# Performance work log

Hardware: AMD Instinct MI355X
Metric: run time of the kernel (lower is better)

The kernel has to match this reference:

```python
import math
import jax, jax.numpy as jnp
from jax import lax

D_MODEL = 2048
BATCH = 4
SEQ = 2048
DEPTH = 4
DEC_BATCH = 128
DEC_SEQ = 1

N_MIXERS = 2
N_SG_LAYERS = (DEPTH + 1) // 2
N_SSM_LAYERS = DEPTH // 2
MIX_WIDTH = D_MODEL
XA_HEADS = 4
XA_HEAD_DIM = D_MODEL // 16
XA_WIDTH = XA_HEADS * XA_HEAD_DIM
N_MEM = 256
TOK_WIDTH = MIX_WIDTH - XA_WIDTH
CHUNK = 128
SG_WIDTH = TOK_WIDTH
SG_GROUP_DIM = 128
SG_GROUPS = SG_WIDTH // SG_GROUP_DIM
SSM_WIDTH = TOK_WIDTH
SSM_GROUP_DIM = 16
SSM_GROUPS = SSM_WIDTH // SSM_GROUP_DIM
SSM_STATE = 64
DT_MIN = 1e-3
DT_MAX = 1e-1
D_FF = ((8 * D_MODEL // 3 + 127) // 128) * 128
CONV_W = 3
EPS = 1e-6


def rmsnorm(x, g):
    x32 = x.astype(jnp.float32)
    y = x32 * lax.rsqrt(jnp.mean(x32 * x32, axis=-1, keepdims=True) + EPS)
    return y.astype(x.dtype) * g


def mem_kv(mem, g, w):
    k, v = jnp.split(rmsnorm(mem, g) @ w, 2, axis=-1)
    b, m = mem.shape[0], mem.shape[1]
    return (k.reshape(b, m, XA_HEADS, XA_HEAD_DIM), v.reshape(b, m, XA_HEADS, XA_HEAD_DIM))


def cross_attend(q, k, v):
    b, l = q.shape[0], q.shape[1]
    qh = q.reshape(b, l, XA_HEADS, XA_HEAD_DIM)
    s = jnp.einsum('blhd,bmhd->bhlm', qh, k).astype(jnp.float32) * (XA_HEAD_DIM ** -0.5)
    p = jax.nn.softmax(s, axis=-1).astype(v.dtype)
    o = jnp.einsum('bhlm,bmhd->blhd', p, v)
    return o.reshape(b, l, XA_WIDTH)


def spatial_gate(v, w_s, b_s):
    b, l, w = v.shape
    pad = (-l) % CHUNK
    vp = jnp.pad(v, ((0, 0), (0, pad), (0, 0)))
    n = vp.shape[1] // CHUNK
    vc = vp.reshape(b, n, CHUNK, SG_GROUPS, SG_GROUP_DIM)
    mask = jnp.tril(jnp.ones((CHUNK, CHUNK), dtype=bool))
    wm = jnp.where(mask, w_s, 0)
    s = jnp.einsum('gts,bnsgd->bntgd', wm, vc) + b_s.T[:, :, None]
    return s.reshape(b, n * CHUNK, w)[:, :l]


def sg_mixer(h, w_in, w_out, g_v, w_s, b_s, mk, mv):
    z = h @ w_in
    uv, q = z[..., :2 * SG_WIDTH], z[..., 2 * SG_WIDTH:]
    u, v = jnp.split(jax.nn.gelu(uv), 2, axis=-1)
    v = rmsnorm(v, g_v)
    tok = u * spatial_gate(v, w_s, b_s)
    out = jnp.concatenate([tok, cross_attend(q, mk, mv)], axis=-1) @ w_out
    return out, v


def s5_scan(u, s_re, s_im, lam_re, lam_im, log_dt, b_re, b_im, c_re, c_im, d):
    f = jnp.float32
    dtype = u.dtype
    bsz, l = u.shape[0], u.shape[1]
    lam_re, lam_im = lam_re.astype(f), lam_im.astype(f)
    dt = jnp.exp(log_dt.astype(f))[:, None]
    ar, ai = lam_re * dt, lam_im * dt
    mag = jnp.exp(ar)
    lb_re, lb_im = mag * jnp.cos(ai), mag * jnp.sin(ai)
    nr, ni = lb_re - 1.0, lb_im
    den = lam_re * lam_re + lam_im * lam_im
    k_re = (nr * lam_re + ni * lam_im) / den
    k_im = (ni * lam_re - nr * lam_im) / den
    ug = u.astype(f).reshape(bsz, l, SSM_GROUPS, SSM_GROUP_DIM)
    bu_re = jnp.einsum('blhc,hpc->blhp', ug, b_re.astype(f))
    bu_im = jnp.einsum('blhc,hpc->blhp', ug, b_im.astype(f))
    x_re = k_re * bu_re - k_im * bu_im
    x_im = k_re * bu_im + k_im * bu_re
    a_re = jnp.broadcast_to(lb_re, x_re.shape)
    a_im = jnp.broadcast_to(lb_im, x_im.shape)

    def combine(e1, e2):
        a1r, a1i, b1r, b1i = e1
        a2r, a2i, b2r, b2i = e2
        return (a2r * a1r - a2i * a1i, a2r * a1i + a2i * a1r,
                a2r * b1r - a2i * b1i + b2r, a2r * b1i + a2i * b1r + b2i)

    _, _, h_re, h_im = lax.associative_scan(combine, (a_re, a_im, x_re, x_im), axis=1)
    steps = jnp.arange(1, l + 1, dtype=f)[:, None, None]
    pmag = jnp.exp(ar * steps)
    p_re, p_im = pmag * jnp.cos(ai * steps), pmag * jnp.sin(ai * steps)
    s0r, s0i = s_re.astype(f)[:, None], s_im.astype(f)[:, None]
    h_re = h_re + p_re * s0r - p_im * s0i
    h_im = h_im + p_re * s0i + p_im * s0r
    y = (jnp.einsum('blhp,hcp->blhc', h_re, c_re.astype(f))
         - jnp.einsum('blhp,hcp->blhc', h_im, c_im.astype(f)))
    y = y.reshape(bsz, l, SSM_WIDTH) + d.astype(f) * u.astype(f)
    return y.astype(dtype), h_re[:, -1].astype(s_re.dtype), h_im[:, -1].astype(s_im.dtype)


def ssm_mixer(h, w_in, w_out, lam_re, lam_im, log_dt, b_re, b_im, c_re, c_im, d,
              w_glu, b_glu, mk, mv, s_re, s_im):
    z = h @ w_in
    u, q = z[..., :SSM_WIDTH], z[..., SSM_WIDTH:]
    y, n_re, n_im = s5_scan(u, s_re, s_im, lam_re, lam_im, log_dt, b_re, b_im, c_re, c_im, d)
    y = jax.nn.gelu(y)
    y = y * jax.nn.sigmoid(y @ w_glu + b_glu)
    out = jnp.concatenate([y, cross_attend(q, mk, mv)], axis=-1) @ w_out
    return out, n_re, n_im


def conv_ffn(h, w_up, conv_w, conv_b, w_down, prev):
    a, g = jnp.split(h @ w_up, 2, axis=-1)
    l = a.shape[1]
    full = jnp.concatenate([prev.astype(a.dtype), a], axis=1)
    c = conv_b
    for j in range(CONV_W):
        c = c + conv_w[j] * full[:, j:j + l]
    y = jax.nn.silu(c) * g
    return y @ w_down, full[:, l:]


def trunk(x, mem_k, mem_v, ssm_re, ssm_im, conv_prev, p):
    sg_v, s_re, s_im, conv_new = [], [], [], []
    for i in range(DEPTH):
        j = i // N_MIXERS
        h = rmsnorm(x, p['g_mix'][i])
        if i % N_MIXERS == 0:
            out, v = sg_mixer(h, p['sg_w_in'][j], p['sg_w_out'][j], p['sg_g_v'][j],
                              p['sg_w_s'][j], p['sg_b_s'][j], mem_k[i], mem_v[i])
            sg_v.append(v)
        else:
            out, r, im = ssm_mixer(h, p['ssm_w_in'][j], p['ssm_w_out'][j], p['ssm_lam_re'][j],
                                   p['ssm_lam_im'][j], p['ssm_log_dt'][j], p['ssm_b_re'][j],
                                   p['ssm_b_im'][j], p['ssm_c_re'][j], p['ssm_c_im'][j],
                                   p['ssm_d'][j], p['ssm_w_glu'][j], p['ssm_b_glu'][j],
                                   mem_k[i], mem_v[i], ssm_re[j], ssm_im[j])
            s_re.append(r)
            s_im.append(im)
        x = x + out
        h = rmsnorm(x, p['g_ffn'][i])
        out, c = conv_ffn(h, p['ffn_w_up'][i], p['ffn_conv_w'][i], p['ffn_conv_b'][i],
                          p['ffn_w_down'][i], conv_prev[i])
        conv_new.append(c)
        x = x + out
    return (rmsnorm(x, p['g_final']), jnp.stack(sg_v), jnp.stack(s_re), jnp.stack(s_im),
            jnp.stack(conv_new))


def setup_inputs(seed: int = 0) -> dict:
    key = jax.random.key(seed)
    ks = iter(jax.random.split(key, 48))
    f = jnp.float32

    def nrm(shape, scale):
        return jax.random.normal(next(ks), shape, f) * scale

    def gain(shape):
        return 1.0 + nrm(shape, 0.01)

    lam_im = (jnp.broadcast_to(jnp.pi * jnp.arange(SSM_STATE, dtype=f), (N_SSM_LAYERS, SSM_GROUPS, SSM_STATE))
              + nrm((N_SSM_LAYERS, SSM_GROUPS, SSM_STATE), 0.01))
    return {
        'x_prompt': nrm((BATCH, SEQ, D_MODEL), 1.0),
        'x_sample': nrm((DEC_BATCH, DEC_SEQ, D_MODEL), 1.0),
        'mem_prompt': nrm((BATCH, N_MEM, D_MODEL), 1.0),
        'cache_mem_k': nrm((DEPTH, DEC_BATCH, N_MEM, XA_HEADS, XA_HEAD_DIM), 1.0),
        'cache_mem_v': nrm((DEPTH, DEC_BATCH, N_MEM, XA_HEADS, XA_HEAD_DIM), 1.0),
        'state_ssm_re': nrm((N_SSM_LAYERS, DEC_BATCH, SSM_GROUPS, SSM_STATE), 0.1),
        'state_ssm_im': nrm((N_SSM_LAYERS, DEC_BATCH, SSM_GROUPS, SSM_STATE), 0.1),
        'state_conv': nrm((DEPTH, DEC_BATCH, CONV_W - 1, D_FF), 1.0),
        'g_mix': gain((DEPTH, D_MODEL)),
        'g_ffn': gain((DEPTH, D_MODEL)),
        'g_mem': gain((DEPTH, D_MODEL)),
        'g_final': gain((D_MODEL,)),
        'w_mem_kv': nrm((DEPTH, D_MODEL, 2 * XA_WIDTH), D_MODEL ** -0.5),
        'sg_w_in': nrm((N_SG_LAYERS, D_MODEL, 2 * SG_WIDTH + XA_WIDTH), D_MODEL ** -0.5),
        'sg_w_out': nrm((N_SG_LAYERS, SG_WIDTH + XA_WIDTH, D_MODEL), (SG_WIDTH + XA_WIDTH) ** -0.5),
        'sg_g_v': gain((N_SG_LAYERS, SG_WIDTH)),
        'sg_w_s': nrm((N_SG_LAYERS, SG_GROUPS, CHUNK, CHUNK), CHUNK ** -0.5),
        'sg_b_s': gain((N_SG_LAYERS, SG_GROUPS, CHUNK)),
        'ssm_w_in': nrm((N_SSM_LAYERS, D_MODEL, SSM_WIDTH + XA_WIDTH), D_MODEL ** -0.5),
        'ssm_w_out': nrm((N_SSM_LAYERS, SSM_WIDTH + XA_WIDTH, D_MODEL), (SSM_WIDTH + XA_WIDTH) ** -0.5),
        'ssm_lam_re': -0.5 + nrm((N_SSM_LAYERS, SSM_GROUPS, SSM_STATE), 0.01),
        'ssm_lam_im': lam_im,
        'ssm_log_dt': jax.random.uniform(next(ks), (N_SSM_LAYERS, SSM_GROUPS), f,
                                         math.log(DT_MIN), math.log(DT_MAX)),
        'ssm_b_re': nrm((N_SSM_LAYERS, SSM_GROUPS, SSM_STATE, SSM_GROUP_DIM), (2 * SSM_GROUP_DIM) ** -0.5),
        'ssm_b_im': nrm((N_SSM_LAYERS, SSM_GROUPS, SSM_STATE, SSM_GROUP_DIM), (2 * SSM_GROUP_DIM) ** -0.5),
        'ssm_c_re': nrm((N_SSM_LAYERS, SSM_GROUPS, SSM_GROUP_DIM, SSM_STATE), SSM_STATE ** -0.5),
        'ssm_c_im': nrm((N_SSM_LAYERS, SSM_GROUPS, SSM_GROUP_DIM, SSM_STATE), SSM_STATE ** -0.5),
        'ssm_d': nrm((N_SSM_LAYERS, SSM_WIDTH), 1.0),
        'ssm_w_glu': nrm((N_SSM_LAYERS, SSM_WIDTH, SSM_WIDTH), SSM_WIDTH ** -0.5),
        'ssm_b_glu': nrm((N_SSM_LAYERS, SSM_WIDTH), 0.01),
        'ffn_w_up': nrm((DEPTH, D_MODEL, 2 * D_FF), D_MODEL ** -0.5),
        'ffn_conv_w': nrm((DEPTH, CONV_W, D_FF), CONV_W ** -0.5),
        'ffn_conv_b': nrm((DEPTH, D_FF), 0.01),
        'ffn_w_down': nrm((DEPTH, D_FF, D_MODEL), D_FF ** -0.5),
    }


def reference(x_prompt, x_sample, mem_prompt, cache_mem_k, cache_mem_v, state_ssm_re, state_ssm_im,
              state_conv, g_mix, g_ffn, g_mem, g_final, w_mem_kv, sg_w_in, sg_w_out, sg_g_v, sg_w_s,
              sg_b_s, ssm_w_in, ssm_w_out, ssm_lam_re, ssm_lam_im, ssm_log_dt, ssm_b_re, ssm_b_im,
              ssm_c_re, ssm_c_im, ssm_d, ssm_w_glu, ssm_b_glu, ffn_w_up, ffn_conv_w, ffn_conv_b,
              ffn_w_down):
    p = {'g_mix': g_mix, 'g_ffn': g_ffn, 'g_final': g_final,
         'sg_w_in': sg_w_in, 'sg_w_out': sg_w_out, 'sg_g_v': sg_g_v, 'sg_w_s': sg_w_s, 'sg_b_s': sg_b_s,
         'ssm_w_in': ssm_w_in, 'ssm_w_out': ssm_w_out, 'ssm_lam_re': ssm_lam_re, 'ssm_lam_im': ssm_lam_im,
# ... rest of the reference not shown
```

## Files before the change

### kernel.hip

```cpp
#include <hip/hip_runtime.h>
#include <cstdio>
#include <cstdint>
namespace pg8 {
#define PG8_LAS __attribute__((address_space(3)))
typedef unsigned short bf16_t;
typedef short bf16x8 __attribute__((ext_vector_type(8)));
typedef float f32x4 __attribute__((ext_vector_type(4)));
typedef unsigned u32x4 __attribute__((ext_vector_type(4)));
constexpr int BM = 256, BK = 64, HALF = 128, HTB = HALF * BK * 2  , STAGE_BYTES = 8 * HTB, NXCD = 8, WGM = 8;

__host__ __device__ __forceinline__ int lds_byte(int r, int c) { const int st = (r >> 4) * 2 + (c >> 5), rr = r & 15, cc = c & 31, ob = rr * 64 + cc * 2; return st * 1024 + (ob ^ (((ob >> 9) & 1) << 5)); }
__host__ __device__ __forceinline__ void stage_rc(int b, int& R, int& C) { const int st = b / 1024, sb = b % 1024, swz = sb ^ (((sb >> 9) & 1) << 5); R = (st >> 1) * 16 + swz / 64; C = (st & 1) * 32 + (swz % 64) / 2; }
__host__ __device__ __forceinline__ int perm32(int rho) { const int n = rho >> 4, i = rho & 15; return 8 * (i >> 2) + 4 * n + (i & 3); }

struct Unit { int pm, pn; };
struct Gemm { const bf16_t* A; const bf16_t* Bt; int M, N, K; };

struct StaticOrder {
    int nM, nN, nwg, G, c;
    __host__ __device__ void init(int M, int N, int G_, int c_) { nM = M / BM; nN = N / BM; nwg = nM * nN; G = G_; c = c_; }
    __host__ __device__ bool next(int i, Unit& u) const {
        const long L = (long)i * G + c; if (L >= nwg) return false;
        int wgid = (int)L; { const int q = nwg / NXCD, r = nwg % NXCD, xcd = wgid % NXCD, off = wgid / NXCD; wgid = (xcd < r ? xcd * (q + 1) : r * (q + 1) + (xcd - r) * q) + off; }
        const int nig = WGM * nN, gid = wgid / nig, fm = gid * WGM, gsz = (nM - fm) < WGM ? (nM - fm) : WGM;
// ... 269 lines not shown
    return v;
}
__device__ __forceinline__ void fadd_atomic(ssq_t* p, float v) { atomicAdd(p, ss_fix(v)); }
__device__ __forceinline__ f32x4 gelu4(f32x4 v) { return (f32x4){gelu_t(v[0]), gelu_t(v[1]), gelu_t(v[2]), gelu_t(v[3])}; }
__device__ __forceinline__ v4u pack8(f32x4 a, f32x4 b) { v4u w; w.x = pk2(a[0], a[1]); w.y = pk2(a[2], a[3]); w.z = pk2(b[0], b[1]); w.w = pk2(b[2], b[3]); return w; }
__device__ __forceinline__ float dot4(f32x4 a) { return (a[0] * a[0] + a[1] * a[1]) + (a[2] * a[2] + a[3] * a[3]); }

typedef const f32x4 (&AccRef)[2][2][4][2];
struct EpiSgIn {
    static constexpr bool PERM = true, AFTER_DRAIN = false;
    const ssq_t* ss; bf16* zu; bf16* zv; bf16* q; ssq_t* ssv;
    __device__ __forceinline__ void operator()(AccRef acc, const pg8::Unit& u, int wr, int wc, int fr, int fq) const {
        const int row0 = u.pm * 256 + wr * 64 + fr, colt = u.pn * 256 + wc * 32 + 8 * fq;
        const int kind = u.pn < 6 ? 0 : (u.pn < 12 ? 1 : 2);
#pragma unroll
        for (int ai = 0; ai < 2; ++ai)
#pragma unroll
            for (int m = 0; m < 4; ++m) {
                const int r = row0 + ai * 128 + m * 16; const float rs = rstd_of(ss[r], 1.f / 2048.f); float sq = 0.f;
#pragma unroll
                for (int bj = 0; bj < 2; ++bj) {
                    f32x4 v0 = acc[ai][bj][m][0] * rs, v1 = acc[ai][bj][m][1] * rs; const int c = colt + bj * 128;
                    if (kind < 2) { v0 = gelu4(v0); v1 = gelu4(v1); }
                    if (kind == 1) sq += dot4(v0) + dot4(v1);
                    bf16* dst = kind == 0 ? zu + (size_t)r * TOKW + c : (kind == 1 ? zv + (size_t)r * TOKW + (c - TOKW) : q + (size_t)r * XAW + (c - 2 * TOKW));
                    *(v4u*)dst = pack8(v0, v1);
                }
                if (kind == 1) { sq += __shfl_xor(sq, 16); sq += __shfl_xor(sq, 32); if (fq == 0) fadd_atomic(ssv + r, sq); }
                asm volatile("" ::: "memory");
            }
    }
};
struct EpiRes {
    static constexpr bool PERM = false, AFTER_DRAIN = false;
    float* xres; bf16* xb; ssq_t* ssn;
    __device__ __forceinline__ void operator()(AccRef acc, const pg8::Unit& u, int wr, int wc, int fr, int fq) const {
        const int row0 = u.pm * 256 + wr * 64 + fr, col0 = u.pn * 256 + wc * 32 + 4 * fq;
#pragma unroll
        for (int ai = 0; ai < 2; ++ai)
#pragma unroll
            for (int m = 0; m < 4; ++m) {
                const int r = row0 + ai * 128 + m * 16; float sq = 0.f;
                float* xp = xres + (size_t)r * D + col0; bf16* bp = xb + (size_t)r * D + col0;
#pragma unroll
                for (int bj = 0; bj < 2; ++bj)
#pragma unroll
                    for (int n = 0; n < 2; ++n) { const int off = bj * 128 + n * 16; const f32x4 o = *(const f32x4*)(xp + off) + acc[ai][bj][m][n]; *(f32x4*)(xp + off) = o; sq += dot4(o);
                        v2u w; w.x = pk2(o[0], o[1]); w.y = pk2(o[2], o[3]); *(v2u*)(bp + off) = w; }
                sq += __shfl_xor(sq, 16); sq += __shfl_xor(sq, 32); if (fq == 0) fadd_atomic(ssn + r, sq);
                asm volatile("" ::: "memory");
            }
    }
};
__device__ __forceinline__ float dpp_f(float old, float src, const int ctrl_sel) {
    const int o = __builtin_bit_cast(int, old), v = __builtin_bit_cast(int, src); int r;
    if (ctrl_sel == 0) r = __builtin_amdgcn_update_dpp(o, v, 0x111, 0xf, 0xf, false);
    else if (ctrl_sel == 1) r = __builtin_amdgcn_update_dpp(o, v, 0x112, 0xf, 0xf, false);
    else if (ctrl_sel == 2) r = __builtin_amdgcn_update_dpp(o, v, 0x121, 0xf, 0xf, false);
    else r = __builtin_amdgcn_update_dpp(o, v, 0x122, 0xf, 0xf, false);
    return __builtin_bit_cast(float, r);
}
struct EpiUp {
    static constexpr bool PERM = true, AFTER_DRAIN = false;
    const ssq_t* ss; bf16* yf; float* out; const float* stc; const float* cw; const float* cb; float* fxa; float* fxg; LAS float* halo; int layer;
    __device__ __forceinline__ void operator()(AccRef acc, const pg8::Unit& u, int wr, int wc, int fr, int fq) const {
        const int row0 = u.pm * 256 + wr * 64 + fr, cl = wc * 32 + 8 * fq, c0 = u.pn * 128 + cl;
        float rs[2][4];
#pragma unroll
        for (int ai = 0; ai < 2; ++ai)
#pragma unroll
            for (int m = 0; m < 4; ++m) rs[ai][m] = rstd_of(ss[row0 + ai * 128 + m * 16], 1.f / 2048.f);
        const bool sample = (u.pm == MP / 256);
        if (!sample) {
            if (fr >= 14) {
#pragma unroll
                for (int ai = 0; ai < 2; ++ai)
#pragma unroll
                    for (int n = 0; n < 2; ++n) *(LAS f32x4*)(halo + ((2 * ai + wr) * 2 + (fr - 14)) * 128 + cl + 4 * n) = acc[ai][0][3][n] * rs[ai][3];
            }
            asm volatile("s_waitcnt lgkmcnt(0)" ::: "memory"); __builtin_amdgcn_s_barrier(); asm volatile("" ::: "memory");
        }
// ... 330 lines not shown
          vp[4 * SG_LD] = (bf16)(c2 & 0xffff); vp[5 * SG_LD] = (bf16)(c2 >> 16); vp[6 * SG_LD] = (bf16)(e2 & 0xffff); vp[7 * SG_LD] = (bf16)(e2 >> 16); } }
    const int nks = (w >> 1) + 1;
    bf16x8 wf[4];
#pragma unroll
    for (int ks = 0; ks < 4; ++ks) wf[ks] = *(const bf16x8*)(wsb + ((size_t)g * 128 + w * 16 + fr) * 128 + ks * 32 + fq * 8);
    __syncthreads();
    f32x4 acc[8];
#pragma unroll
    for (int dt = 0; dt < 8; ++dt) { acc[dt] = (f32x4){0.f, 0.f, 0.f, 0.f};
#pragma unroll
        for (int ks = 0; ks < 4; ++ks) if (ks < nks) { const bf16x8 vf = *(const LAS bf16x8*)(Vt + (dt * 16 + fr) * SG_LD + ks * 32 + fq * 8); acc[dt] = __builtin_amdgcn_mfma_f32_16x16x32_bf16(vf, wf[ks], acc[dt], 0, 0, 0); } }
    const int t = w * 16 + fr, r = row0 + t; const float bias = b_s[g * 128 + t];
#pragma unroll
    for (int dt = 0; dt < 8; ++dt) { const int c = g * 128 + dt * 16 + fq * 4; const v2u uw = *(const v2u*)(zu + (size_t)r * TOKW + c);
        v2u ow; ow.x = pk2(bflo(uw.x) * (acc[dt][0] + bias), bfhi(uw.x) * (acc[dt][1] + bias)); ow.y = pk2(bflo(uw.y) * (acc[dt][2] + bias), bfhi(uw.y) * (acc[dt][3] + bias));
        *(v2u*)(mix + (size_t)r * D + c) = ow; }
    __syncthreads();
}

__device__ __forceinline__ void s5_state_task(LAS unsigned char* lds, bf16* uh, const bf16* bt2_l, const float* lb16_l, float* out, int j, int task, int tid) {
    const int b = task / NGRP, h = task % NGRP, lane = tid & 63, w = tid >> 6, fr = lane & 15, fq = lane >> 4;
    LAS float* S = (LAS float*)lds;
    bf16x8 af[8];
    const bf16* ap = uh + ((size_t)(h * 512 + b * 128 + w * 16 + fr)) * KH + fq * 8;
#pragma unroll
    for (int ks = 0; ks < 8; ++ks) af[ks] = *(const bf16x8*)(ap + ks * 32);
#pragma unroll
    for (int nt = 0; nt < 8; ++nt) { f32x4 acc = (f32x4){0.f, 0.f, 0.f, 0.f}; const bf16* bp = bt2_l + ((size_t)(h * 128 + nt * 16 + fr)) * 256 + fq * 8;
#pragma unroll
        for (int ks = 0; ks < 8; ++ks) { const bf16x8 bf = *(const bf16x8*)(bp + ks * 32); acc = __builtin_amdgcn_mfma_f32_16x16x32_bf16(af[ks], bf, acc, 0, 0, 0); }
#pragma unroll
        for (int jj = 0; jj < 4; ++jj) S[(w * 16 + fq * 4 + jj) * 129 + nt * 16 + fr] = acc[jj]; }
    __syncthreads();
    if (w == 0) {
        const int p = lane; const float lr = lb16_l[(h * 64 + p) * 2], li = lb16_l[(h * 64 + p) * 2 + 1]; float hr = 0.f, hi = 0.f;
        bf16* up = uh + ((size_t)(h * 512 + b * 128)) * KH + 256 + p;
#pragma unroll 4
        for (int m = 0; m < 128; ++m) { up[(size_t)m * KH] = (bf16)(pk2(hr, 0.f) & 0xffff); up[(size_t)m * KH + 64] = (bf16)(pk2(hi, 0.f) & 0xffff);
            const float sr = S[m * 129 + p], si = S[m * 129 + 64 + p]; const float t = lr * hr - li * hi + sr; hi = lr * hi + li * hr + si; hr = t; }
        out[OFF_SRP + ((size_t)(j * 4 + b) * NGRP + h) * 64 + p] = hr; out[OFF_SIP + ((size_t)(j * 4 + b) * NGRP + h) * 64 + p] = hi;
    }
    __syncthreads();
}
__device__ __forceinline__ void s5_sample_task(const float* us, const float* st_re, const float* st_im, const float* lbt_l, const float* bbar_l, const float* c_re_l, const float* c_im_l, const float* d_l,
                                               float* out, bf16* yb, int j, int task, int lane) {
    const int b = task / NGRP, h = task % NGRP, p = lane;
    float u[16];
#pragma unroll
    for (int c4 = 0; c4 < 4; ++c4) { const f32x4 t = *(const f32x4*)(us + (size_t)b * TOKW + h * 16 + c4 * 4); u[c4 * 4] = t[0]; u[c4 * 4 + 1] = t[1]; u[c4 * 4 + 2] = t[2]; u[c4 * 4 + 3] = t[3]; }
    float xr = 0.f, xi = 0.f; const float* bb = bbar_l + ((size_t)(h * 64 + p)) * 32;
#pragma unroll
    for (int c2 = 0; c2 < 8; ++c2) { const f32x4 t = *(const f32x4*)(bb + c2 * 4); xr += t[0] * u[2 * c2] + t[2] * u[2 * c2 + 1]; xi += t[1] * u[2 * c2] + t[3] * u[2 * c2 + 1]; }
    const size_t si_ = ((size_t)(j * MS + b) * NGRP + h) * 64 + p; const float s0r = st_re[si_], s0i = st_im[si_], lr = lbt_l[(h * 64 + p) * 2], li = lbt_l[(h * 64 + p) * 2 + 1];
    const float hr = lr * s0r - li * s0i + xr, hi = lr * s0i + li * s0r + xi;
    out[OFF_SRS + si_] = hr; out[OFF_SIS + si_] = hi;
    float yv = 0.f;
#pragma unroll
    for (int c = 0; c < 16; ++c) { float t = c_re_l[((size_t)(h * 16 + c)) * 64 + p] * hr - c_im_l[((size_t)(h * 16 + c)) * 64 + p] * hi; t = wave_sum(t); t += d_l[h * 16 + c] * u[c]; yv = (lane == c) ? t : yv; }
    if (lane < 16) yb[(size_t)(MP + b) * TOKW + h * 16 + lane] = (bf16)(pk2(gelu_t(yv), 0.f) & 0xffff);
}

struct SEpiRes {
    float* xres; bf16* xb; ssq_t* ssn;
    __device__ __forceinline__ void operator()(f32x4 v, int m, int c) const {
        const int r = MP + m; float* xp = xres + (size_t)r * D + c; const f32x4 o = *(const f32x4*)xp + v; *(f32x4*)xp = o;
        v2u w; w.x = pk2(o[0], o[1]); w.y = pk2(o[2], o[3]); *(v2u*)(xb + (size_t)r * D + c) = w;
        float sq = dot4(o); sq += __shfl_xor(sq, 1); sq += __shfl_xor(sq, 2); sq += __shfl_xor(sq, 4); if ((threadIdx.x & 7) == 0) fadd_atomic(ssn + r, sq);
    }
};
struct SEpiSsmIn {
    const ssq_t* ss; float* us; bf16* q;
    __device__ __forceinline__ void operator()(f32x4 v, int m, int c) const {
        const int r = MP + m; v = v * rstd_of(ss[r], 1.f / 2048.f);
        if (c < TOKW) *(f32x4*)(us + (size_t)m * TOKW + c) = v;
        else { v2u w; w.x = pk2(v[0], v[1]); w.y = pk2(v[2], v[3]); *(v2u*)(q + (size_t)r * XAW + (c - TOKW)) = w; }
    }
};
template <class SEpi>
__device__ __forceinline__ void skinny_sample(LAS unsigned char* lds, const bf16* As, const bf16* Bt, int K, const SEpi& E, int blk, int tid) {
    if (blk >= 256) return;
    const int lane = tid & 63, w = __builtin_amdgcn_readfirstlane(tid >> 6), fr = lane & 15, fq = lane >> 4, m0 = (blk & 3) * 32, n0 = (blk >> 2) * 32;
    f32x4 acc[2][2];
#pragma unroll
    for (int a = 0; a < 2; ++a)
#pragma unroll
        for (int b = 0; b < 2; ++b) acc[a][b] = (f32x4){0.f, 0.f, 0.f, 0.f};
    const int nks = K >> 5; const bf16* bp = Bt + (size_t)(n0 + fr) * K + fq * 8; const bf16* ap = As + (size_t)(m0 + fr) * K + fq * 8; const size_t r16 = (size_t)16 * K;
#pragma unroll 4
    for (int ks = w; ks < nks; ks += 8) {
        const bf16x8 b0 = *(const bf16x8*)(bp + ks * 32), b1 = *(const bf16x8*)(bp + r16 + ks * 32), a0 = *(const bf16x8*)(ap + ks * 32), a1 = *(const bf16x8*)(ap + r16 + ks * 32);
        acc[0][0] = __builtin_amdgcn_mfma_f32_16x16x32_bf16(b0, a0, acc[0][0], 0, 0, 0); acc[0][1] = __builtin_amdgcn_mfma_f32_16x16x32_bf16(b1, a0, acc[0][1], 0, 0, 0);
        acc[1][0] = __builtin_amdgcn_mfma_f32_16x16x32_bf16(b0, a1, acc[1][0], 0, 0, 0); acc[1][1] = __builtin_amdgcn_mfma_f32_16x16x32_bf16(b1, a1, acc[1][1], 0, 0, 0);
    }
    LAS float* red = (LAS float*)lds;
#pragma unroll
    for (int a = 0; a < 2; ++a)
#pragma unroll
        for (int b = 0; b < 2; ++b) *(LAS f32x4*)(red + ((w * 32 + a * 16 + fr) * 32 + b * 16 + fq * 4)) = acc[a][b];
    __syncthreads();
// ... 63 lines not shown
#define W_DOWN ((bf16*)(ws + WS_WDOWN))
#define W_MEM ((bf16*)(ws + WS_WMEM))
#define WSB ((bf16*)(ws + WS_WSB))
#define TB ((bf16*)(ws + WS_TB))
#define BT2 ((bf16*)(ws + WS_BT2))
#define LBT ((float*)(ws + WS_LBT))
#define LB16 ((float*)(ws + WS_LB16))
#define BBART ((float*)(ws + WS_BBAR))
#define XRES ((float*)(ws + WS_XRES))
#define XB ((bf16*)(ws + WS_XB))
#define MEMB ((bf16*)(ws + WS_MEMB))
#define MKV ((bf16*)(ws + WS_MKV))
#define ZU ((bf16*)(ws + WS_ZU))
#define ZV ((bf16*)(ws + WS_ZV))
#define QB ((bf16*)(ws + WS_Q))
#define MIX ((bf16*)(ws + WS_MIX))
#define AG ((bf16*)(ws + WS_AG))
#define YF ((bf16*)(ws + WS_Y))
#define UH ((bf16*)(ws + WS_UH))
#define YB ((bf16*)(ws + WS_YB))
#define US ((float*)(ws + WS_US))
#define FXA ((float*)(ws + WS_FXA))
#define FXG ((float*)(ws + WS_FXG))
    for (int u = threadIdx.x; u < 128; u += NTHR) MISC[u] = 0u;
    __syncthreads();
    XcdBarrier bar = xcd_barrier_post(ctl + CW_BAR, MISC + 8);
    const int lo = args.lo, hi = args.hi; int ph = 0;
#ifndef PHM
#define PHM 0xFFFFFFFFu
#endif
#ifndef DUPM
#define DUPM 0u
#endif
#define PH_BEGIN(k) if (((PHM >> (k)) & 1u) && ph >= lo && ph < hi) for (int rep_ = 0; rep_ < (((DUPM >> (k)) & 1u) ? 2 : 1); ++rep_) { unsigned z_; asm volatile("s_mov_b32 %0, 0" : "=s"(z_)); const Args* ap = (const Args*)((const char*)&args + z_); int tid = threadIdx.x; asm volatile("" : "+v"(tid)); const int lane = tid & 63, wave = __builtin_amdgcn_readfirstlane(tid >> 6); const int gw = blk * NWAVES + wave, NGW = G * NWAVES, gtid = blk * NTHR + tid, NT = G * NTHR; (void)lane; (void)gw; (void)NGW; (void)gtid; (void)NT;
#define PH_END do { if (ph >= lo && ph + 1 < hi) xcd_barrier(bar); ++ph; } while (0)

    PH_BEGIN(0)
        {
            LAS bf16* T = (LAS bf16*)lds; f32x4 v[8]; int t = blk; P0Desc d, dn;
            if (t < P0_NTILES) { d = p0_decode(t, ap->in, ws); p0_load(d, v, tid); }
#pragma unroll 1
            while (t < P0_NTILES) {
                p0_to_lds(d, v, T, tid);
                __syncthreads();
                const int tn = t + G; dn = d;
                if (tn < P0_NTILES) { dn = p0_decode(tn, ap->in, ws); p0_load(dn, v, tid); }
                p0_store(d, T, tid);
                __syncthreads();
                t = tn; d = dn;
            }
        }
        for (int r = gw; r < MT + MMEM; r += NGW) {
            if (r < MT) { const float* src = r < MP ? x_prompt + (size_t)r * D : (r < MREAL ? x_sample + (size_t)(r - MP) * D : nullptr); p0_row(src, XRES + (size_t)r * D, XB + (size_t)r * D, SSX + r, lane); }
            else { const int m = r - MT; p0_row(mem_prompt + (size_t)m * D, nullptr, MEMB + (size_t)m * D, SSMEM + m, lane); }
        }
    }
    PH_END;
    PH_BEGIN(1)
        if (blk < 64 || G <= 64) {
            pg8::Gemm g{MEMB, W_MEM, MMEM, 4096, D}; pg8::StaticOrder S; S.init(MMEM, 4096, G, blk);
            EpiMem E{SSMEM, out, MKV};
            pg8::gemm_phase<EpiMem, pg8::StaticOrder, true, true>(lds, g, S, E);
        }
        if (blk >= 64 || G <= 64) {
            const int b0 = G <= 64 ? blk : blk - 64, gs = G <= 64 ? G : G - 64;
            for (int e = b0 * NTHR + tid; e < 2 * 12 * 128 * 128 / 4; e += gs * NTHR) { const int e4 = e * 4, s = e4 & 127, t = (e4 >> 7) & 127; const f32x4 wv = *(const f32x4*)(sg_w_s + e4);
                v2u o; o.x = pk2(s <= t ? wv[0] : 0.f, s + 1 <= t ? wv[1] : 0.f); o.y = pk2(s + 2 <= t ? wv[2] : 0.f, s + 3 <= t ? wv[3] : 0.f); *(v2u*)(WSB + e4) = o; }
            for (int un = b0; un < 2 * NGRP; un += gs) { const int j = un / NGRP, h = un % NGRP;
                s5_tables((LAS float*)lds, j, h, lam_re, lam_im, log_dt, b_re, b_im, c_re, c_im, ssm_d, TB, BT2, LBT, LB16, BBART, tid); }
        }
    }
    PH_END;
#pragma unroll 1
    for (int li = 0; li < 4; ++li) {
        const int j = li >> 1;
        const ssq_t* ss_mix = SSX + (size_t)(2 * li) * MT; ssq_t* ss_ffn = SSX + (size_t)(2 * li + 1) * MT; ssq_t* ss_next = SSX + (size_t)(2 * li + 2) * MT;
        const bf16* mkv_l = MKV + (size_t)li * 1024 * 1024;
        if ((li & 1) == 0) {
            PH_BEGIN(2)
                pg8::Gemm g{XB, W_SGIN + (size_t)j * SGN * D, MT, SGN, D}; pg8::StaticOrder S; S.init(MT, SGN, G, blk);
                EpiSgIn E{ss_mix, ZU, ZV, QB, SSV + (size_t)j * MT};
                pg8::gemm_phase<EpiSgIn, pg8::StaticOrder, true, true>(lds, g, S, E);
            }
            PH_END;
            PH_BEGIN(3)
                const ssq_t* ssv = SSV + (size_t)j * MT; const float* gv = sg_g_v + j * TOKW;
#pragma unroll 1
                for (int un = blk; un < 768; un += G) sg_unit(lds, ZU, ZV, ssv, gv, WSB + (size_t)j * 12 * 128 * 128, sg_b_s + j * 12 * 128, MIX, un, tid);
#pragma unroll 1
                for (int un = blk; un < 256; un += G) attn_prompt_unit(lds, QB, mkv_l, MIX, un, tid);
#pragma unroll 1
                for (int un = blk; un < 256; un += G) attn_sample_unit(lds, QB, cache_k, cache_v, MIX, li, un, tid);
                for (int e = gtid; e < MS * TOKW / 8; e += NT) { const int b = e / 192, c = (e % 192) * 8, g = c >> 7, r = MP + b;
                    const float rsv = rstd_of(ssv[r], 1.f / 1536.f); const v4u vw = *(const v4u*)(ZV + (size_t)r * TOKW + c), uw = *(const v4u*)(ZU + (size_t)r * TOKW + c);
                    const f32x4 g0 = *(const f32x4*)(gv + c), g1 = *(const f32x4*)(gv + c + 4);
                    const f32x4 n0 = (f32x4){bflo(vw.x) * rsv * g0[0], bfhi(vw.x) * rsv * g0[1], bflo(vw.y) * rsv * g0[2], bfhi(vw.y) * rsv * g0[3]};
                    const f32x4 n1 = (f32x4){bflo(vw.z) * rsv * g1[0], bfhi(vw.z) * rsv * g1[1], bflo(vw.w) * rsv * g1[2], bfhi(vw.w) * rsv * g1[3]};
                    float* so = out + OFF_SGV + (size_t)(j * MS + b) * TOKW + c; *(f32x4*)so = n0; *(f32x4*)(so + 4) = n1;
                    const float w00 = sg_w_s[((size_t)(j * 12 + g) * 128) * 128], bs = sg_b_s[(j * 12 + g) * 128];
                    const f32x4 t0 = (f32x4){bflo(uw.x), bfhi(uw.x), bflo(uw.y), bfhi(uw.y)} * (n0 * w00 + bs), t1 = (f32x4){bflo(uw.z), bfhi(uw.z), bflo(uw.w), bfhi(uw.w)} * (n1 * w00 + bs);
                    *(v4u*)(MIX + (size_t)r * D + c) = pack8(t0, t1); }
            }
            PH_END;
        } else {
            PH_BEGIN(4)
                pg8::Gemm g{XB, W_SSMIN + (size_t)j * D * D, MP, D, D}; pg8::StaticOrder S; S.init(MP, D, G, blk);
                EpiSsmIn E{ss_mix, UH, US, QB};
                pg8::gemm_phase<EpiSsmIn, pg8::StaticOrder, true, true>(lds, g, S, E);
                SEpiSsmIn SE{ss_mix, US, QB}; skinny_sample(lds, XB + (size_t)MP * D, W_SSMIN + (size_t)j * D * D, D, SE, blk, tid);
            }
            PH_END;
            PH_BEGIN(5)
#pragma unroll 1
                for (int tk = blk; tk < 4 * NGRP; tk += G) s5_state_task(lds, UH, BT2 + (size_t)j * NGRP * 128 * 256, LB16 + (size_t)j * NGRP * 64 * 2, out, j, tk, tid);
#pragma unroll 1
                for (int tk = gw; tk < MS * NGRP; tk += NGW)
                    s5_sample_task(US, st_re, st_im, LBT + (size_t)j * NGRP * 64 * 2, BBART + (size_t)j * NGRP * 64 * 32, c_re + (size_t)j * NGRP * 1024, c_im + (size_t)j * NGRP * 1024, ssm_d + j * TOKW, out, YB, j, tk, lane);
#pragma unroll 1
                for (int un = blk; un < 256; un += G) attn_prompt_unit(lds, QB, mkv_l, MIX, un, tid);
#pragma unroll 1
                for (int un = blk; un < 256; un += G) attn_sample_unit(lds, QB, cache_k, cache_v, MIX, li, un, tid);
            }
            PH_END;
            PH_BEGIN(6)
                int kh = KH; asm volatile("" : "+s"(kh)); pg8::Gemm g{UH, TB + (size_t)j * NGRP * 256 * KH, NGRP * 512, NGRP * 256, kh}; ToepOrder S{G, blk};
                EpiToep E{YB};
                pg8::gemm_phase<EpiToep, ToepOrder, true, true>(lds, g, S, E);
            }
            PH_END;
            PH_BEGIN(7)
                pg8::Gemm g{YB, W_GLU + (size_t)j * TOKW * TOKW, MT, TOKW, TOKW}; pg8::StaticOrder S; S.init(MT, TOKW, G, blk);
                EpiGlu E{YB, b_glu + j * TOKW, MIX};
                pg8::gemm_phase<EpiGlu, pg8::StaticOrder, true, true>(lds, g, S, E);
            }
            PH_END;
        }
        PH_BEGIN(8)
            const bf16* wo = (li & 1) ? W_SSMOUT + (size_t)j * D * D : W_SGOUT + (size_t)j * D * D;
            pg8::Gemm g{MIX, wo, MP, D, D}; pg8::StaticOrder S; S.init(MP, D, G, blk);
            EpiRes E{XRES, XB, ss_ffn};
            pg8::gemm_phase<EpiRes, pg8::StaticOrder, true, true>(lds, g, S, E);
            SEpiRes SE{XRES, XB, ss_ffn}; skinny_sample(lds, MIX + (size_t)MP * D, wo, D, SE, blk, tid);
        }
        PH_END;
        PH_BEGIN(9)
            pg8::Gemm g{XB, W_UP + (size_t)li * NUP * D, MT, NUP, D}; pg8::StaticOrder S; S.init(MT, NUP, G, blk);
            EpiUp E{ss_ffn, YF, out, st_conv + (size_t)li * MS * 2 * DFF, conv_w + (size_t)li * 3 * DFF, conv_b + (size_t)li * DFF, FXA, FXG, (LAS float*)(lds + HALO_OFF), li};
            pg8::gemm_phase<EpiUp, pg8::StaticOrder, true, true>(lds, g, S, E);
        }
        PH_END;
        PH_BEGIN(10)
            const float* cw = conv_w + (size_t)li * 3 * DFF; const float* cb = conv_b + (size_t)li * DFF;
            for (int e = gtid; e < 32 * (DFF / 4); e += NT) {
                const int pm = e / (DFF / 4), c = (e % (DFF / 4)) * 4; if ((pm & 7) == 0) continue;
                const f32x4 am2 = *(const f32x4*)(FXA + ((size_t)((pm - 1) * 4 + 2)) * DFF + c), am1 = *(const f32x4*)(FXA + ((size_t)((pm - 1) * 4 + 3)) * DFF + c);
                const f32x4 a0 = *(const f32x4*)(FXA + ((size_t)(pm * 4)) * DFF + c), a1 = *(const f32x4*)(FXA + ((size_t)(pm * 4 + 1)) * DFF + c);
                const f32x4 g0 = *(const f32x4*)(FXG + ((size_t)(pm * 2)) * DFF + c), g1 = *(const f32x4*)(FXG + ((size_t)(pm * 2 + 1)) * DFF + c);
                const f32x4 k0 = *(const f32x4*)(cw + c), k1 = *(const f32x4*)(cw + DFF + c), k2 = *(const f32x4*)(cw + 2 * DFF + c), kb = *(const f32x4*)(cb + c);
                f32x4 y0, y1;
#pragma unroll
                for (int i = 0; i < 4; ++i) { const float c0_ = kb[i] + k0[i] * am2[i] + k1[i] * am1[i] + k2[i] * a0[i], c1_ = kb[i] + k0[i] * am1[i] + k1[i] * a0[i] + k2[i] * a1[i];
                    y0[i] = c0_ * sigmoid_f(c0_) * g0[i]; y1[i] = c1_ * sigmoid_f(c1_) * g1[i]; }
                v2u w0, w1; w0.x = pk2(y0[0], y0[1]); w0.y = pk2(y0[2], y0[3]); w1.x = pk2(y1[0], y1[1]); w1.y = pk2(y1[2], y1[3]);
                *(v2u*)(YF + (size_t)(pm * 256) * DFF + c) = w0; *(v2u*)(YF + (size_t)(pm * 256 + 1) * DFF + c) = w1;
            }
        }
        PH_END;
        PH_BEGIN(11)
            pg8::Gemm g{YF, W_DOWN + (size_t)li * D * DFF, MP, D, DFF}; pg8::StaticOrder S; S.init(MP, D, G, blk);
            EpiRes E{XRES, XB, ss_next};
            pg8::gemm_phase<EpiRes, pg8::StaticOrder, true, true>(lds, g, S, E);
            SEpiRes SE{XRES, XB, ss_next}; skinny_sample(lds, YF + (size_t)MP * DFF, W_DOWN + (size_t)li * D * DFF, DFF, SE, blk, tid);
        }
        PH_END;
    }
    PH_BEGIN(12)
#pragma unroll 1
        for (int r = gw; r < MREAL; r += NGW) {
            const f32x4* xr = (const f32x4*)(XRES + (size_t)r * D); f32x4 v[8]; float s = 0.f;
#pragma unroll
            for (int jj = 0; jj < 8; ++jj) { v[jj] = xr[lane + 64 * jj]; s += dot4(v[jj]); }
            const float rs = rsqrtf(wave_sum(s) * (1.f / 2048.f) + EPS);
            f32x4* o = (f32x4*)(out + (r < MP ? OFF_YP + (size_t)r * D : OFF_YS + (size_t)(r - MP) * D));
#pragma unroll
            for (int jj = 0; jj < 8; ++jj) o[lane + 64 * jj] = v[jj] * rs * ((const f32x4*)g_final)[lane + 64 * jj];
        }
    }
    PH_END;
#undef PH_BEGIN
#undef PH_END
}
#undef x_prompt
#undef x_sample
#undef mem_prompt
#undef cache_k
#undef cache_v
#undef st_re
#undef st_im
#undef st_conv
#undef g_mix
#undef g_ffn
#undef g_mem
#undef g_final
#undef w_mem_kv
#undef sg_w_in
#undef sg_w_out
#undef sg_g_v
#undef sg_w_s
#undef sg_b_s
#undef ssm_w_in
#undef ssm_w_out
#undef lam_re
#undef lam_im
#undef log_dt
// ... 81 lines not shown
```

Before: 3.909 ms.

## Drop fp32 residual stream, parallelise S5 scan across waves, batch sample SSM tasks

The fp32 residual buffer XRES is removed and the residual is kept only in bf16 (XB). The residual epilogues and the final norm now read and write bf16, which halves residual memory traffic but rounds the residual to bf16 at every layer. The S5 prompt state scan moves from a single wave to all 8 waves, using a chunked scan with a lambda^16 carry. The sample S5 task now processes 8 batch rows per wave with weights preloaded into registers and a butterfly shuffle reduction. Debug-only SUBREP duplication macros are also added.

```diff
diff --git a/kernel.hip b/kernel.hip
--- a/kernel.hip
+++ b/kernel.hip
@@ -325,21 +325,19 @@
     }
 };
 struct EpiRes {
-    static constexpr bool PERM = false, AFTER_DRAIN = false;
-    float* xres; bf16* xb; ssq_t* ssn;
+    static constexpr bool PERM = true, AFTER_DRAIN = false;
+    bf16* xb; ssq_t* ssn;
     __device__ __forceinline__ void operator()(AccRef acc, const pg8::Unit& u, int wr, int wc, int fr, int fq) const {
-        const int row0 = u.pm * 256 + wr * 64 + fr, col0 = u.pn * 256 + wc * 32 + 4 * fq;
+        const int row0 = u.pm * 256 + wr * 64 + fr, col0 = u.pn * 256 + wc * 32 + 8 * fq;
 #pragma unroll
         for (int ai = 0; ai < 2; ++ai)
 #pragma unroll
             for (int m = 0; m < 4; ++m) {
-                const int r = row0 + ai * 128 + m * 16; float sq = 0.f;
-                float* xp = xres + (size_t)r * D + col0; bf16* bp = xb + (size_t)r * D + col0;
-#pragma unroll
-                for (int bj = 0; bj < 2; ++bj)
-#pragma unroll
-                    for (int n = 0; n < 2; ++n) { const int off = bj * 128 + n * 16; const f32x4 o = *(const f32x4*)(xp + off) + acc[ai][bj][m][n]; *(f32x4*)(xp + off) = o; sq += dot4(o);
-                        v2u w; w.x = pk2(o[0], o[1]); w.y = pk2(o[2], o[3]); *(v2u*)(bp + off) = w; }
+                const int r = row0 + ai * 128 + m * 16; float sq = 0.f; bf16* bp = xb + (size_t)r * D + col0;
+#pragma unroll
+                for (int bj = 0; bj < 2; ++bj) { const v4u xw = *(const v4u*)(bp + bj * 128);
+                    const f32x4 o0 = (f32x4){bflo(xw.x), bfhi(xw.x), bflo(xw.y), bfhi(xw.y)} + acc[ai][bj][m][0], o1 = (f32x4){bflo(xw.z), bfhi(xw.z), bflo(xw.w), bfhi(xw.w)} + acc[ai][bj][m][1];
+                    sq += dot4(o0) + dot4(o1); *(v4u*)(bp + bj * 128) = pack8(o0, o1); }
                 sq += __shfl_xor(sq, 16); sq += __shfl_xor(sq, 32); if (fq == 0) fadd_atomic(ssn + r, sq);
                 asm volatile("" ::: "memory");
             }
@@ -736,39 +734,69 @@
 #pragma unroll
         for (int jj = 0; jj < 4; ++jj) S[(w * 16 + fq * 4 + jj) * 129 + nt * 16 + fr] = acc[jj]; }
     __syncthreads();
-    if (w == 0) {
-        const int p = lane; const float lr = lb16_l[(h * 64 + p) * 2], li = lb16_l[(h * 64 + p) * 2 + 1]; float hr = 0.f, hi = 0.f;
-        bf16* up = uh + ((size_t)(h * 512 + b * 128)) * KH + 256 + p;
-#pragma unroll 4
-        for (int m = 0; m < 128; ++m) { up[(size_t)m * KH] = (bf16)(pk2(hr, 0.f) & 0xffff); up[(size_t)m * KH + 64] = (bf16)(pk2(hi, 0.f) & 0xffff);
+    {
+        const int p = lane; const float lr = lb16_l[(h * 64 + p) * 2], li = lb16_l[(h * 64 + p) * 2 + 1];
+        LAS float* Tb = S + 128 * 129;
+        float tr = 0.f, ti = 0.f;
+#pragma unroll
+        for (int k = 0; k < 16; ++k) { const int m = w * 16 + k; const float sr = S[m * 129 + p], si = S[m * 129 + 64 + p]; const float t = lr * tr - li * ti + sr; ti = lr * ti + li * tr + si; tr = t; }
+        Tb[w * 128 + p] = tr; Tb[w * 128 + 64 + p] = ti;
+        float Lr = lr, Li = li;
+#pragma unroll
+        for (int q = 0; q < 4; ++q) { const float t = Lr * Lr - Li * Li; Li = 2.f * Lr * Li; Lr = t; }
+        __syncthreads();
+        float hr = 0.f, hi = 0.f;
+        for (int w2 = 0; w2 < w; ++w2) { const float t = Lr * hr - Li * hi + Tb[w2 * 128 + p]; hi = Lr * hi + Li * hr + Tb[w2 * 128 + 64 + p]; hr = t; }
+        bf16* up = uh + ((size_t)(h * 512 + b * 128 + w * 16)) * KH + 256 + p;
+#pragma unroll
+        for (int k = 0; k < 16; ++k) { const int m = w * 16 + k; up[(size_t)k * KH] = (bf16)(pk2(hr, 0.f) & 0xffff); up[(size_t)k * KH + 64] = (bf16)(pk2(hi, 0.f) & 0xffff);
             const float sr = S[m * 129 + p], si = S[m * 129 + 64 + p]; const float t = lr * hr - li * hi + sr; hi = lr * hi + li * hr + si; hr = t; }
-        out[OFF_SRP + ((size_t)(j * 4 + b) * NGRP + h) * 64 + p] = hr; out[OFF_SIP + ((size_t)(j * 4 + b) * NGRP + h) * 64 + p] = hi;
+        if (w == 7) { out[OFF_SRP + ((size_t)(j * 4 + b) * NGRP + h) * 64 + p] = hr; out[OFF_SIP + ((size_t)(j * 4 + b) * NGRP + h) * 64 + p] = hi; }
     }
     __syncthreads();
 }
 __device__ __forceinline__ void s5_sample_task(const float* us, const float* st_re, const float* st_im, const float* lbt_l, const float* bbar_l, const float* c_re_l, const float* c_im_l, const float* d_l,
                                                float* out, bf16* yb, int j, int task, int lane) {
-    const int b = task / NGRP, h = task % NGRP, p = lane;
-    float u[16];
-#pragma unroll
-    for (int c4 = 0; c4 < 4; ++c4) { const f32x4 t = *(const f32x4*)(us + (size_t)b * TOKW + h * 16 + c4 * 4); u[c4 * 4] = t[0]; u[c4 * 4 + 1] = t[1]; u[c4 * 4 + 2] = t[2]; u[c4 * 4 + 3] = t[3]; }
-    float xr = 0.f, xi = 0.f; const float* bb = bbar_l + ((size_t)(h * 64 + p)) * 32;
-#pragma unroll
-    for (int c2 = 0; c2 < 8; ++c2) { const f32x4 t = *(const f32x4*)(bb + c2 * 4); xr += t[0] * u[2 * c2] + t[2] * u[2 * c2 + 1]; xi += t[1] * u[2 * c2] + t[3] * u[2 * c2 + 1]; }
-    const size_t si_ = ((size_t)(j * MS + b) * NGRP + h) * 64 + p; const float s0r = st_re[si_], s0i = st_im[si_], lr = lbt_l[(h * 64 + p) * 2], li = lbt_l[(h * 64 + p) * 2 + 1];
-    const float hr = lr * s0r - li * s0i + xr, hi = lr * s0i + li * s0r + xi;
-    out[OFF_SRS + si_] = hr; out[OFF_SIS + si_] = hi;
-    float yv = 0.f;
-#pragma unroll
-    for (int c = 0; c < 16; ++c) { float t = c_re_l[((size_t)(h * 16 + c)) * 64 + p] * hr - c_im_l[((size_t)(h * 16 + c)) * 64 + p] * hi; t = wave_sum(t); t += d_l[h * 16 + c] * u[c]; yv = (lane == c) ? t : yv; }
-    if (lane < 16) yb[(size_t)(MP + b) * TOKW + h * 16 + lane] = (bf16)(pk2(gelu_t(yv), 0.f) & 0xffff);
+    const int h = task >> 4, b0 = (task & 15) * 8, p = lane, co = lane >> 2;
+    float bbr[16], bbi[16], cr[16], ci[16];
+    const float* bb = bbar_l + ((size_t)(h * 64 + p)) * 32;
+#pragma unroll
+    for (int c2 = 0; c2 < 8; ++c2) { const f32x4 t = *(const f32x4*)(bb + c2 * 4); bbr[2 * c2] = t[0]; bbi[2 * c2] = t[1]; bbr[2 * c2 + 1] = t[2]; bbi[2 * c2 + 1] = t[3]; }
+#pragma unroll
+    for (int c = 0; c < 16; ++c) { cr[c] = c_re_l[((size_t)(h * 16 + c)) * 64 + p]; ci[c] = c_im_l[((size_t)(h * 16 + c)) * 64 + p]; }
+    const float lr = lbt_l[(h * 64 + p) * 2], li = lbt_l[(h * 64 + p) * 2 + 1], dd = d_l[h * 16 + co];
+    const bool b5 = (lane & 32) != 0, b4 = (lane & 16) != 0, b3 = (lane & 8) != 0, b2 = (lane & 4) != 0;
+#pragma unroll 1
+    for (int bi_ = 0; bi_ < 8; ++bi_) {
+        const int b = b0 + bi_; float u[16];
+#pragma unroll
+        for (int c4 = 0; c4 < 4; ++c4) { const f32x4 t = *(const f32x4*)(us + (size_t)b * TOKW + h * 16 + c4 * 4); u[c4 * 4] = t[0]; u[c4 * 4 + 1] = t[1]; u[c4 * 4 + 2] = t[2]; u[c4 * 4 + 3] = t[3]; }
+        const float uco = us[(size_t)b * TOKW + h * 16 + co];
+        float xr = 0.f, xi = 0.f;
+#pragma unroll
+        for (int c = 0; c < 16; ++c) { xr += bbr[c] * u[c]; xi += bbi[c] * u[c]; }
+        const size_t si_ = ((size_t)(j * MS + b) * NGRP + h) * 64 + p; const float s0r = st_re[si_], s0i = st_im[si_];
+        const float hr = lr * s0r - li * s0i + xr, hi = lr * s0i + li * s0r + xi;
+        out[OFF_SRS + si_] = hr; out[OFF_SIS + si_] = hi;
+        float w8[8], w4[4], w2[2], w1;
+#pragma unroll
+        for (int i = 0; i < 8; ++i) { const float va = cr[i] * hr - ci[i] * hi, vb = cr[i + 8] * hr - ci[i + 8] * hi; w8[i] = (b5 ? vb : va) + __shfl_xor(b5 ? va : vb, 32); }
+#pragma unroll
+        for (int i = 0; i < 4; ++i) w4[i] = (b4 ? w8[i + 4] : w8[i]) + __shfl_xor(b4 ? w8[i] : w8[i + 4], 16);
+#pragma unroll
+        for (int i = 0; i < 2; ++i) w2[i] = (b3 ? w4[i + 2] : w4[i]) + __shfl_xor(b3 ? w4[i] : w4[i + 2], 8);
+        w1 = (b2 ? w2[1] : w2[0]) + __shfl_xor(b2 ? w2[0] : w2[1], 4);
+        w1 += __shfl_xor(w1, 2); w1 += __shfl_xor(w1, 1);
+        const float yv = w1 + dd * uco;
+        if ((lane & 3) == 0) yb[(size_t)(MP + b) * TOKW + h * 16 + co] = (bf16)(pk2(gelu_t(yv), 0.f) & 0xffff);
+    }
 }
 
 struct SEpiRes {
-    float* xres; bf16* xb; ssq_t* ssn;
+    bf16* xb; ssq_t* ssn;
     __device__ __forceinline__ void operator()(f32x4 v, int m, int c) const {
-        const int r = MP + m; float* xp = xres + (size_t)r * D + c; const f32x4 o = *(const f32x4*)xp + v; *(f32x4*)xp = o;
-        v2u w; w.x = pk2(o[0], o[1]); w.y = pk2(o[2], o[3]); *(v2u*)(xb + (size_t)r * D + c) = w;
+        const int r = MP + m; bf16* bp = xb + (size_t)r * D + c; const v2u xw = *(const v2u*)bp; const f32x4 o = (f32x4){bflo(xw.x), bfhi(xw.x), bflo(xw.y), bfhi(xw.y)} + v;
+        v2u w; w.x = pk2(o[0], o[1]); w.y = pk2(o[2], o[3]); *(v2u*)bp = w;
         float sq = dot4(o); sq += __shfl_xor(sq, 1); sq += __shfl_xor(sq, 2); sq += __shfl_xor(sq, 4); if ((threadIdx.x & 7) == 0) fadd_atomic(ssn + r, sq);
     }
 };
@@ -898,6 +926,10 @@
 #ifndef DUPM
 #define DUPM 0u
 #endif
+#ifndef DUPSUB
+#define DUPSUB 0u
+#endif
+#define SUBREP(k) for (int srep_ = 0; srep_ < (((DUPSUB >> (k)) & 1u) ? 2 : 1); ++srep_)
 #define PH_BEGIN(k) if (((PHM >> (k)) & 1u) && ph >= lo && ph < hi) for (int rep_ = 0; rep_ < (((DUPM >> (k)) & 1u) ? 2 : 1); ++rep_) { unsigned z_; asm volatile("s_mov_b32 %0, 0" : "=s"(z_)); const Args* ap = (const Args*)((const char*)&args + z_); int tid = threadIdx.x; asm volatile("" : "+v"(tid)); const int lane = tid & 63, wave = __builtin_amdgcn_readfirstlane(tid >> 6); const int gw = blk * NWAVES + wave, NGW = G * NWAVES, gtid = blk * NTHR + tid, NT = G * NTHR; (void)lane; (void)gw; (void)NGW; (void)gtid; (void)NT;
 #define PH_END do { if (ph >= lo && ph + 1 < hi) xcd_barrier(bar); ++ph; } while (0)
 
@@ -917,7 +949,7 @@
             }
         }
         for (int r = gw; r < MT + MMEM; r += NGW) {
-            if (r < MT) { const float* src = r < MP ? x_prompt + (size_t)r * D : (r < MREAL ? x_sample + (size_t)(r - MP) * D : nullptr); p0_row(src, XRES + (size_t)r * D, XB + (size_t)r * D, SSX + r, lane); }
+            if (r < MT) { const float* src = r < MP ? x_prompt + (size_t)r * D : (r < MREAL ? x_sample + (size_t)(r - MP) * D : nullptr); p0_row(src, nullptr, XB + (size_t)r * D, SSX + r, lane); }
             else { const int m = r - MT; p0_row(mem_prompt + (size_t)m * D, nullptr, MEMB + (size_t)m * D, SSMEM + m, lane); }
         }
     }
@@ -951,10 +983,13 @@
             PH_END;
             PH_BEGIN(3)
                 const ssq_t* ssv = SSV + (size_t)j * MT; const float* gv = sg_g_v + j * TOKW;
+                SUBREP(0)
 #pragma unroll 1
                 for (int un = blk; un < 768; un += G) sg_unit(lds, ZU, ZV, ssv, gv, WSB + (size_t)j * 12 * 128 * 128, sg_b_s + j * 12 * 128, MIX, un, tid);
+                SUBREP(1)
 #pragma unroll 1
                 for (int un = blk; un < 256; un += G) attn_prompt_unit(lds, QB, mkv_l, MIX, un, tid);
+                SUBREP(2)
 #pragma unroll 1
                 for (int un = blk; un < 256; un += G) attn_sample_unit(lds, QB, cache_k, cache_v, MIX, li, un, tid);
                 for (int e = gtid; e < MS * TOKW / 8; e += NT) { const int b = e / 192, c = (e % 192) * 8, g = c >> 7, r = MP + b;
@@ -977,13 +1012,17 @@
             }
             PH_END;
             PH_BEGIN(5)
+                SUBREP(3)
 #pragma unroll 1
                 for (int tk = blk; tk < 4 * NGRP; tk += G) s5_state_task(lds, UH, BT2 + (size_t)j * NGRP * 128 * 256, LB16 + (size_t)j * NGRP * 64 * 2, out, j, tk, tid);
-#pragma unroll 1
-                for (int tk = gw; tk < MS * NGRP; tk += NGW)
+                SUBREP(4)
+#pragma unroll 1
+                for (int tk = gw; tk < NGRP * 16; tk += NGW)
                     s5_sample_task(US, st_re, st_im, LBT + (size_t)j * NGRP * 64 * 2, BBART + (size_t)j * NGRP * 64 * 32, c_re + (size_t)j * NGRP * 1024, c_im + (size_t)j * NGRP * 1024, ssm_d + j * TOKW, out, YB, j, tk, lane);
+                SUBREP(1)
 #pragma unroll 1
                 for (int un = blk; un < 256; un += G) attn_prompt_unit(lds, QB, mkv_l, MIX, un, tid);
+                SUBREP(2)
 #pragma unroll 1
                 for (int un = blk; un < 256; un += G) attn_sample_unit(lds, QB, cache_k, cache_v, MIX, li, un, tid);
             }
@@ -1004,9 +1043,9 @@
         PH_BEGIN(8)
             const bf16* wo = (li & 1) ? W_SSMOUT + (size_t)j * D * D : W_SGOUT + (size_t)j * D * D;
             pg8::Gemm g{MIX, wo, MP, D, D}; pg8::StaticOrder S; S.init(MP, D, G, blk);
-            EpiRes E{XRES, XB, ss_ffn};
+            EpiRes E{XB, ss_ffn};
             pg8::gemm_phase<EpiRes, pg8::StaticOrder, true, true>(lds, g, S, E);
-            SEpiRes SE{XRES, XB, ss_ffn}; skinny_sample(lds, MIX + (size_t)MP * D, wo, D, SE, blk, tid);
+            SEpiRes SE{XB, ss_ffn}; skinny_sample(lds, MIX + (size_t)MP * D, wo, D, SE, blk, tid);
         }
         PH_END;
         PH_BEGIN(9)
@@ -1034,18 +1073,18 @@
         PH_END;
         PH_BEGIN(11)
             pg8::Gemm g{YF, W_DOWN + (size_t)li * D * DFF, MP, D, DFF}; pg8::StaticOrder S; S.init(MP, D, G, blk);
-            EpiRes E{XRES, XB, ss_next};
+            EpiRes E{XB, ss_next};
             pg8::gemm_phase<EpiRes, pg8::StaticOrder, true, true>(lds, g, S, E);
-            SEpiRes SE{XRES, XB, ss_next}; skinny_sample(lds, YF + (size_t)MP * DFF, W_DOWN + (size_t)li * D * DFF, DFF, SE, blk, tid);
+            SEpiRes SE{XB, ss_next}; skinny_sample(lds, YF + (size_t)MP * DFF, W_DOWN + (size_t)li * D * DFF, DFF, SE, blk, tid);
         }
         PH_END;
     }
     PH_BEGIN(12)
 #pragma unroll 1
         for (int r = gw; r < MREAL; r += NGW) {
-            const f32x4* xr = (const f32x4*)(XRES + (size_t)r * D); f32x4 v[8]; float s = 0.f;
-#pragma unroll
-            for (int jj = 0; jj < 8; ++jj) { v[jj] = xr[lane + 64 * jj]; s += dot4(v[jj]); }
+            const v2u* xr = (const v2u*)(XB + (size_t)r * D); f32x4 v[8]; float s = 0.f;
+#pragma unroll
+            for (int jj = 0; jj < 8; ++jj) { const v2u xw = xr[lane + 64 * jj]; v[jj] = (f32x4){bflo(xw.x), bfhi(xw.x), bflo(xw.y), bfhi(xw.y)}; s += dot4(v[jj]); }
             const float rs = rsqrtf(wave_sum(s) * (1.f / 2048.f) + EPS);
             f32x4* o = (f32x4*)(out + (r < MP ? OFF_YP + (size_t)r * D : OFF_YS + (size_t)(r - MP) * D));
 #pragma unroll
```

Result: faster. 3.649 ms (-6.7%).
